# Kernel tuning notes

Hardware: AMD Instinct MI355X
Metric: run time of the kernel (lower is better)

Reference implementation:

```python
import jax, jax.numpy as jnp
from jax import lax
import numpy as np

D_MODEL = 2048
BATCH = 4
SEQ = 8192
DEPTH = 1
DEC_BATCH = 8
DEC_SEQ = 64
PAST_LEN = 2048

CHUNK = 64
EPS = 1e-6
M_EXPAND = 2
M_D_INNER = M_EXPAND * D_MODEL
M_HEAD_DIM = 64
M_N_HEADS = M_D_INNER // M_HEAD_DIM
M_N_GROUPS = 8
M_D_STATE = 128
M_D_CONV = 4
M_CONV_DIM = M_D_INNER + 2 * M_N_GROUPS * M_D_STATE
F_N_HEADS = 16
F_HEAD_DIM = 128
F_WIDTH = F_N_HEADS * F_HEAD_DIM
Q_BLOCK = 128
D_FF = 5504
FFN_CONV = 3
N_MOD = 6
IN_SIZES = (M_D_INNER, M_CONV_DIM, M_N_HEADS, F_WIDTH, F_WIDTH, F_WIDTH, F_N_HEADS, D_MODEL, D_MODEL)
IN_COLS = M_D_INNER + M_CONV_DIM + M_N_HEADS + 3 * F_WIDTH + F_N_HEADS + 2 * D_MODEL


def _rms(x):
    xf = x.astype(jnp.float32)
    return (xf * lax.rsqrt(jnp.mean(xf * xf, axis=-1, keepdims=True) + EPS)).astype(x.dtype)


def _split_cols(t, sizes):
    outs, off = [], 0
    for s in sizes:
        outs.append(t[..., off:off + s])
        off += s
    return outs


def _causal_dwconv(u, buf, w, b):
    width = w.shape[0]
    L = u.shape[1]
    up = jnp.concatenate([buf.astype(u.dtype), u], axis=1)
    y = b
    for j in range(width):
        y = y + up[:, j:j + L] * w[j]
    return y, up[:, L:]


def _ssd(x, dt, a, bm, cm, h0):
    bsz, L, H, P = x.shape
    G, N = bm.shape[2], bm.shape[3]
    Hg = H // G
    Q = min(CHUNK, L)
    nc = L // Q

    def to_chunks(t):
        return jnp.moveaxis(t.reshape((bsz, nc, Q) + t.shape[2:]), 1, 0)

    xs = (to_chunks(x.reshape(bsz, L, G, Hg, P)), to_chunks(dt.reshape(bsz, L, G, Hg)),
          to_chunks(bm), to_chunks(cm))
    causal = jnp.tril(jnp.ones((Q, Q), dtype=bool))
    a_g = a.astype(jnp.float32).reshape(G, Hg)

    def step(h, inp):
        xc, dtc, bc, cc = inp
        cum = jnp.cumsum(dtc.astype(jnp.float32) * a_g, axis=1)
        seg = cum[:, :, None] - cum[:, None, :]
        lmat = jnp.exp(jnp.where(causal[None, :, :, None, None], seg, -jnp.inf))
        xdt = xc * dtc[..., None]
        cb = jnp.einsum('bqgn,bsgn->bqsg', cc, bc)
        y = jnp.einsum('bqsg,bqsgh,bsghp->bqghp', cb, lmat, xdt)
        y = y + jnp.einsum('bqgn,bghpn->bqghp', cc, h) * jnp.exp(cum)[..., None]
        decay_end = jnp.exp(cum[:, -1:] - cum)
        h = h * jnp.exp(cum[:, -1])[..., None, None] + jnp.einsum('bsgn,bsgh,bsghp->bghpn', bc, decay_end, xdt)
        return h, y.astype(jnp.float32)

    h, ys = lax.scan(step, h0.astype(jnp.float32).reshape(bsz, G, Hg, P, N), xs)
    y = jnp.moveaxis(ys, 0, 1).reshape(bsz, L, H, P).astype(x.dtype)
    return y, h.reshape(bsz, H, P, N).astype(h0.dtype)


def _fox_attention(q, k, v, cum_q, cum_k, pos_q, pos_k):
    bsz, T, H, Dh = q.shape
    QB = min(Q_BLOCK, T)
    nb = T // QB
    scale = Dh ** -0.5
    ck = jnp.swapaxes(cum_k, 1, 2)

    def blocks(t):
        return jnp.moveaxis(t.reshape((bsz, nb, QB) + t.shape[2:]), 1, 0)

    def one(args):
        qi, cqi, pi = args
        s = jnp.einsum('bqhd,bkhd->bhqk', qi, k).astype(jnp.float32) * scale
        s = s + jnp.swapaxes(cqi, 1, 2)[..., None] - ck[:, :, None, :]
        mask = pos_k[None, :] <= pi[:, None]
        p = jax.nn.softmax(jnp.where(mask, s, -jnp.inf), axis=-1)
        return jnp.einsum('bhqk,bkhd->bqhd', p.astype(v.dtype), v)

    o = lax.map(one, (blocks(q), blocks(cum_q), pos_q.reshape(nb, QB)))
    return jnp.moveaxis(o, 0, 1).reshape(bsz, T, H, Dh)


def _layer(x, c, k_past, v_past, logf_past, ssm_h0, mconv_buf, ffn_buf, p):
    bsz, T, _ = x.shape
    p0 = k_past.shape[1]
    mod = jnp.einsum('bd,de->be', jax.nn.silu(c), p['w_ada']) + p['b_ada']
    sh1, sc1, g1, sh2, sc2, g2 = jnp.split(mod, N_MOD, axis=-1)
    h = _rms(x) * p['norm1_w'] * (1 + sc1[:, None]) + sh1[:, None]
    proj = jnp.einsum('btd,de->bte', h, p['w_in'])
    z, xbc, dt_raw, q, k, v, f_raw, gm_raw, gf_raw = _split_cols(proj, IN_SIZES)

    xbc, new_mconv = _causal_dwconv(xbc, mconv_buf, p['m_conv_w'], p['m_conv_b'])
    xbc = jax.nn.silu(xbc)
    xm, bm, cm = _split_cols(xbc, (M_D_INNER, M_N_GROUPS * M_D_STATE, M_N_GROUPS * M_D_STATE))
    xm = xm.reshape(bsz, T, M_N_HEADS, M_HEAD_DIM)
    dt = jax.nn.softplus(dt_raw + p['m_dt_bias'])
    a = -jnp.exp(p['m_a_log'])
    ym, new_h = _ssd(xm, dt, a, bm.reshape(bsz, T, M_N_GROUPS, M_D_STATE),
                     cm.reshape(bsz, T, M_N_GROUPS, M_D_STATE), ssm_h0)
    ym = (ym + xm * p['m_d'][:, None]).reshape(bsz, T, M_D_INNER) * jax.nn.silu(z)
    ym = _rms(ym.reshape(bsz, T, M_N_GROUPS, M_D_INNER // M_N_GROUPS)).reshape(bsz, T, M_D_INNER) * p['m_norm_w']
    ym = jnp.einsum('bte,ed->btd', ym, p['w_proj_m'])

    q = _rms(q.reshape(bsz, T, F_N_HEADS, F_HEAD_DIM)) * p['q_norm_w']
    k = _rms(k.reshape(bsz, T, F_N_HEADS, F_HEAD_DIM)) * p['k_norm_w']
    v = v.reshape(bsz, T, F_N_HEADS, F_HEAD_DIM)
    logf = jax.nn.log_sigmoid((f_raw + p['f_bias']).astype(jnp.float32))
    k_all = jnp.concatenate([k_past.astype(k.dtype), k], axis=1)
    v_all = jnp.concatenate([v_past.astype(v.dtype), v], axis=1)
    cum_all = jnp.cumsum(jnp.concatenate([logf_past.astype(jnp.float32), logf], axis=1), axis=1)
    pos_k = jnp.arange(p0 + T)
    yf = _fox_attention(q, k_all, v_all, cum_all[:, p0:], cum_all, p0 + jnp.arange(T), pos_k)
    yf = jnp.einsum('bte,ed->btd', yf.reshape(bsz, T, F_WIDTH), p['w_proj_f'])

    mix = jax.nn.sigmoid(gm_raw) * ym + jax.nn.sigmoid(gf_raw) * yf
    x = x + g1[:, None] * jnp.einsum('btd,de->bte', mix, p['w_out'])

    h2 = _rms(x) * p['norm2_w'] * (1 + sc2[:, None]) + sh2[:, None]
    u = jnp.einsum('btd,de->bte', h2, p['w_up'])
    u, new_ffn = _causal_dwconv(u, ffn_buf, p['ffn_conv_w'], p['ffn_conv_b'])
    ua, ub = _split_cols(u, (D_FF, D_FF))
    x = x + g2[:, None] * jnp.einsum('btf,fd->btd', jax.nn.silu(ua) * ub, p['w_down'])
    return x, k, v, logf.astype(x.dtype), new_h, new_mconv, new_ffn


def setup_inputs(seed: int = 0) -> dict:
    key = jax.random.key(seed)
    ks = iter(jax.random.split(key, 40))

    def nrm(shape, s=1.0):
        return s * jax.random.normal(next(ks), shape, jnp.float32)

    def uni(shape, lo, hi):
        return jax.random.uniform(next(ks), shape, jnp.float32, lo, hi)

    dt0 = jnp.exp(uni((DEPTH, M_N_HEADS), np.log(1e-3), np.log(1e-1)))
    return {
        "x_prompt": nrm((BATCH, SEQ, D_MODEL)),
        "x_sample": nrm((DEC_BATCH, DEC_SEQ, D_MODEL)),
        "c_prompt": nrm((BATCH, D_MODEL)),
        "c_sample": nrm((DEC_BATCH, D_MODEL)),
        "cache_fox_k": nrm((DEPTH, DEC_BATCH, PAST_LEN, F_N_HEADS, F_HEAD_DIM)),
        "cache_fox_v": nrm((DEPTH, DEC_BATCH, PAST_LEN, F_N_HEADS, F_HEAD_DIM)),
        "cache_fox_logf": jax.nn.log_sigmoid(2.0 + nrm((DEPTH, DEC_BATCH, PAST_LEN, F_N_HEADS))),
        "state_ssm": nrm((DEPTH, DEC_BATCH, M_N_HEADS, M_HEAD_DIM, M_D_STATE), 0.1),
        "state_mamba_conv": nrm((DEPTH, DEC_BATCH, M_D_CONV - 1, M_CONV_DIM)),
        "state_ffn_conv": nrm((DEPTH, DEC_BATCH, FFN_CONV - 1, 2 * D_FF)),
        "norm1_w": 1.0 + nrm((DEPTH, D_MODEL), 0.02),
        "norm2_w": 1.0 + nrm((DEPTH, D_MODEL), 0.02),
        "w_ada": nrm((DEPTH, D_MODEL, N_MOD * D_MODEL), 0.5 * D_MODEL ** -0.5),
        "b_ada": nrm((DEPTH, N_MOD * D_MODEL), 0.02),
        "w_in": nrm((DEPTH, D_MODEL, IN_COLS), D_MODEL ** -0.5),
        "m_conv_w": nrm((DEPTH, M_D_CONV, M_CONV_DIM), M_D_CONV ** -0.5),
        "m_conv_b": nrm((DEPTH, M_CONV_DIM), 0.02),
        "m_dt_bias": dt0 + jnp.log(-jnp.expm1(-dt0)),
        "m_a_log": jnp.log(uni((DEPTH, M_N_HEADS), 1.0, 16.0)),
        "m_d": 1.0 + nrm((DEPTH, M_N_HEADS), 0.02),
        "m_norm_w": 1.0 + nrm((DEPTH, M_D_INNER), 0.02),
        "f_bias": 2.0 + nrm((DEPTH, F_N_HEADS), 0.1),
        "q_norm_w": 1.0 + nrm((DEPTH, F_HEAD_DIM), 0.02),
        "k_norm_w": 1.0 + nrm((DEPTH, F_HEAD_DIM), 0.02),
        "w_proj_m": nrm((DEPTH, M_D_INNER, D_MODEL), M_D_INNER ** -0.5),
        "w_proj_f": nrm((DEPTH, F_WIDTH, D_MODEL), F_WIDTH ** -0.5),
        "w_out": nrm((DEPTH, D_MODEL, D_MODEL), D_MODEL ** -0.5),
        "w_up": nrm((DEPTH, D_MODEL, 2 * D_FF), D_MODEL ** -0.5),
        "ffn_conv_w": nrm((DEPTH, FFN_CONV, 2 * D_FF), FFN_CONV ** -0.5),
        "ffn_conv_b": nrm((DEPTH, 2 * D_FF), 0.02),
        "w_down": nrm((DEPTH, D_FF, D_MODEL), D_FF ** -0.5),
    }


def reference(x_prompt, x_sample, c_prompt, c_sample, cache_fox_k, cache_fox_v, cache_fox_logf,
              state_ssm, state_mamba_conv, state_ffn_conv, norm1_w, norm2_w, w_ada, b_ada, w_in,
              m_conv_w, m_conv_b, m_dt_bias, m_a_log, m_d, m_norm_w, f_bias, q_norm_w, k_norm_w,
              w_proj_m, w_proj_f, w_out, w_up, ffn_conv_w, ffn_conv_b, w_down):
    bp, dtp = x_prompt.shape[0], x_prompt.dtype
    xp, xs = x_prompt, x_sample
    outs_p = [[] for _ in range(6)]
# ... rest of the reference not shown
```

## Files before the change

kernel.hip:

```cpp
#include <hip/hip_runtime.h>
#include <hip/hip_cooperative_groups.h>
#include <hip/hip_bf16.h>
#include <cstdio>
#include <cstdint>
namespace cg = cooperative_groups;
namespace pg8 {
#define PG8_LAS __attribute__((address_space(3)))
typedef unsigned short bf16_t;
typedef short bf16x8 __attribute__((ext_vector_type(8)));
typedef float f32x4 __attribute__((ext_vector_type(4)));
typedef unsigned u32x4 __attribute__((ext_vector_type(4)));
constexpr int BM = 256, BK = 64, HALF = 128, HTB = HALF * BK * 2  , STAGE_BYTES = 8 * HTB, NXCD = 8, WGM = 8;

__host__ __device__ __forceinline__ int lds_byte(int r, int c) { const int st = (r >> 4) * 2 + (c >> 5), rr = r & 15, cc = c & 31, ob = rr * 64 + cc * 2; return st * 1024 + (ob ^ (((ob >> 9) & 1) << 5)); }
__host__ __device__ __forceinline__ void stage_rc(int b, int& R, int& C) { const int st = b / 1024, sb = b % 1024, swz = sb ^ (((sb >> 9) & 1) << 5); R = (st >> 1) * 16 + swz / 64; C = (st & 1) * 32 + (swz % 64) / 2; }
__host__ __device__ __forceinline__ int perm32(int rho) { const int n = rho >> 4, i = rho & 15; return 8 * (i >> 2) + 4 * n + (i & 3); }

struct Unit { int pm, pn; };
struct Gemm { const bf16_t* A; const bf16_t* Bt; int M, N, K; };

struct StaticOrder {
    int nM, nN, nwg, G, c;
    __host__ __device__ void init(int M, int N, int G_, int c_) { nM = M / BM; nN = N / BM; nwg = nM * nN; G = G_; c = c_; }
    __host__ __device__ bool next(int i, Unit& u) const {
// ... 499 lines not shown
    for (int j = 0; j < 4; ++j) { const int n = (lane >> 3) + 8 * j; const float* s = scr + (8 * c) * 33 + n;
        if (n0 + n < N) { const int row = (MAP == 1) ? map_in(n0 + n) : (MAP == 2) ? map_up(n0 + n) : (n0 + n);
            u32x4 o; o.x = pk2(s[0 * 33], s[1 * 33]); o.y = pk2(s[2 * 33], s[3 * 33]); o.z = pk2(s[4 * 33], s[5 * 33]); o.w = pk2(s[6 * 33], s[7 * 33]);
            *(u32x4*)(WT + (size_t)row * K + k0 + 8 * c) = o; } }
    asm volatile("s_waitcnt lgkmcnt(0)" ::: "memory");
}
__device__ __forceinline__ void phase_prep(KPrm p, const Ctx cx, unsigned char* lds) {
    const int tid = cx.tid, lane = tid & 63, wid = tid >> 6, G = cx.G;
    unsigned char* ws = p->ws;
    {
        float* scr = (float*)(lds + wid * 8448);
        const int gw = cx.bid * 8 + wid, NGW = G * 8;
        constexpr int I_IN = 32 * 643, I_PM = 64 * 64, I_PF = 32 * 64, I_OUT = 32 * 64, I_UP = 32 * 344, I_DN = 86 * 64;
        constexpr int NIT = I_IN + I_PM + I_PF + I_OUT + I_UP + I_DN;
        for (int it = gw; it < NIT; it += NGW) {
            int r = it;
            if (r < I_IN) { tr_item<1>(p->in[I_WIN], DM, NIN, (u16*)(ws + W_WIN), scr, r, lane); continue; } r -= I_IN;
            if (r < I_PM) { tr_item<0>(p->in[I_WPM], DI, DM, (u16*)(ws + W_WPM), scr, r, lane); continue; } r -= I_PM;
            if (r < I_PF) { tr_item<0>(p->in[I_WPF], DM, DM, (u16*)(ws + W_WPF), scr, r, lane); continue; } r -= I_PF;
            if (r < I_OUT) { tr_item<0>(p->in[I_WOUT], DM, DM, (u16*)(ws + W_WOUT), scr, r, lane); continue; } r -= I_OUT;
            if (r < I_UP) { tr_item<2>(p->in[I_WUP], DM, DFF2, (u16*)(ws + W_WUP), scr, r, lane); continue; } r -= I_UP;
            tr_item<0>(p->in[I_WDN], DFF, DM, (u16*)(ws + W_WDN), scr, r, lane);
        }
    }
    __syncthreads();
    {
        float* sl = (float*)lds;
        float* red = (float*)(lds + 12 * 2048 * 4);
        for (int e = tid; e < 12 * 2048; e += 512) { const int b = e >> 11, i = e & 2047; const float cv = (b < 4) ? p->in[I_CP][b * 2048 + i] : p->in[I_CS][(b - 4) * 2048 + i]; sl[e] = siluf_(cv); }
        __syncthreads();
        const float* wada = p->in[I_WADA]; float* mod = (float*)(ws + W_MOD);
        const int col = tid & 31, part = tid >> 5;
        for (int item = cx.bid; item < NMOD / 32; item += G) {
            float acc[12];
#pragma unroll
            for (int b = 0; b < 12; ++b) acc[b] = 0.f;
            const float* wp = wada + (size_t)(part * 128) * NMOD + item * 32 + col;
#pragma unroll 4
            for (int d = 0; d < 128; ++d) { const float w = wp[(size_t)d * NMOD];
#pragma unroll
                for (int b = 0; b < 12; ++b) acc[b] += sl[b * 2048 + part * 128 + d] * w; }
#pragma unroll
            for (int b = 0; b < 12; ++b) red[(part * 12 + b) * 32 + col] = acc[b];
            __syncthreads();
            if (tid < 384) { const int b = tid >> 5; float s = p->in[I_BADA][item * 32 + col];
#pragma unroll
                for (int q = 0; q < 16; ++q) s += red[(q * 12 + b) * 32 + col];
                mod[b * NMOD + item * 32 + col] = s; }
            __syncthreads();
        }
    }
    {
        u16* Ks = (u16*)p->out; u16* Vs = Ks + (size_t)NBS * SKVS * DM;
        const size_t tot8 = (size_t)NBS * PAST * DM / 8, gt = (size_t)cx.bid * 512 + tid, GT = (size_t)G * 512;
        for (size_t i = gt; i < 2 * tot8; i += GT) { const int which = i >= tot8; const size_t j = i - (which ? tot8 : 0);
            const size_t sb = j / ((size_t)PAST * 256), rem = j % ((size_t)PAST * 256), row = rem >> 8, c8 = rem & 255;
            const float* src = p->in[which ? I_CV : I_CK] + ((sb * PAST + row) * DM + c8 * 8);
            const f32x4 a = *(const f32x4*)src, b = *(const f32x4*)(src + 4);
            u32x4 o; o.x = pk2(a[0], a[1]); o.y = pk2(a[2], a[3]); o.z = pk2(b[0], b[1]); o.w = pk2(b[2], b[3]);
            *(u32x4*)((which ? Vs : Ks) + ((sb * SKVS + row) * DM + c8 * 8)) = o; }
    }
}
__device__ __forceinline__ void phase_norm(KPrm p, const Ctx cx, int which) {
    const int tid = cx.tid, lane = tid & 63, wid = tid >> 6;
    const int gw = cx.bid * 8 + wid, NGW = cx.G * 8;
    const float* mod = (const float*)(p->ws + W_MOD); u16* H = (u16*)(p->ws + W_H);
    const float* nw = p->in[which ? I_N2W : I_N1W];
    const int osh = which ? 6144 : 0, osc = which ? 8192 : 2048;
    for (int row = gw; row < M; row += NGW) {
        const float* xr = which ? (p->out + (size_t)row * DM) : ((row < MP) ? p->in[I_XP] + (size_t)row * DM : p->in[I_XS] + (size_t)(row - MP) * DM);
        const float* mr = mod + (size_t)mod_row(row) * NMOD;
        f32x4 v[8]; float ss = 0.f;
#pragma unroll
        for (int j = 0; j < 8; ++j) { v[j] = ((const f32x4*)xr)[lane + 64 * j]; ss += (v[j][0] * v[j][0] + v[j][1] * v[j][1]) + (v[j][2] * v[j][2] + v[j][3] * v[j][3]); }
        const float rs = rsqrtf(wave_sum(ss) * (1.f / DM) + EPS);
#pragma unroll
        for (int j = 0; j < 8; ++j) { const int col = 4 * (lane + 64 * j);
            const f32x4 w = *(const f32x4*)(nw + col), sc = *(const f32x4*)(mr + osc + col), sh = *(const f32x4*)(mr + osh + col);
            const f32x4 o = v[j] * rs * w * (sc + 1.f) + sh;
            u32x2 q; q.x = pk2(o[0], o[1]); q.y = pk2(o[2], o[3]);
            *(u32x2*)(H + (size_t)row * DM + col) = q; }
    }
}
constexpr int SXP = 72, SNP = 136, SYP = 68;
constexpr int L_XT = 0, L_CN = L_XT + 64 * SXP * 2, L_BN = L_CN + 64 * SNP * 2, L_BWT = L_BN + 64 * SNP * 2, L_MS = L_BWT + 128 * SXP * 2, L_HS = L_MS + 64 * SXP * 2,
              L_YS = L_HS + 64 * SNP * 2, L_DT = L_YS + 64 * SYP * 4, L_CUM = L_DT + 256, L_SSD_END = L_CUM + 256;
static_assert(L_SSD_END <= 131072, "ssd lds");
__device__ __forceinline__ u32x4 ssd_raw8(const u16* rp, const float* hp, int seqpos, bool smp) {
    if (seqpos >= 0) return *(const u32x4*)rp;
    u32x4 o = {0u, 0u, 0u, 0u};
    if (smp) { const float* s = hp; const f32x4 a = *(const f32x4*)s, b = *(const f32x4*)(s + 4);
        o.x = pk2(a[0], a[1]); o.y = pk2(a[2], a[3]); o.z = pk2(b[0], b[1]); o.w = pk2(b[2], b[3]); }
    return o;
}
__device__ __forceinline__ void phase_ssd(KPrm p, const Ctx cx, unsigned char* lds) {
    const int tid = cx.tid, lane = tid & 63, wid = tid >> 6, quad = lane >> 4, l15 = lane & 15;
    u16* XT = (u16*)(lds + L_XT); u16* CN = (u16*)(lds + L_CN); u16* BN = (u16*)(lds + L_BN); u16* BWT = (u16*)(lds + L_BWT);
    u16* MSm = (u16*)(lds + L_MS); u16* HS = (u16*)(lds + L_HS); float* YS = (float*)(lds + L_YS); float* DT = (float*)(lds + L_DT); float* CUM = (float*)(lds + L_CUM);
    const u16* XBC = (const u16*)(p->ws + W_XBC); u16* Z = (u16*)(p->ws + W_Z); const float* SM = (const float*)(p->ws + W_SMALL);
    const float* cw = p->in[I_MCW]; const float* cb = p->in[I_MCB];
    const int cg8 = tid & 31, tq = tid >> 5, cgx = tid & 7, tx = tid >> 3;
    const int pb = wid >> 1;
    for (int ch = cx.bid; ch < 256 + 512; ch += cx.G) {
        const bool smp = ch >= 256; int b, hd, nc; long rowbase;
        if (!smp) { b = ch >> 6; hd = ch & 63; nc = TP / 64; rowbase = (long)b * TP; } else { const int su = ch - 256; b = su >> 6; hd = su & 63; nc = 1; rowbase = MP + (long)b * TS; }
        const int g = hd >> 3;
        const float a_h = -__expf(p->in[I_ALOG][hd]), dtb = p->in[I_DTB][hd], Dh = p->in[I_MD][hd];
        const int bccol = (cg8 < 16) ? (4096 + g * 128 + cg8 * 8) : (5120 + g * 128 + (cg8 - 16) * 8);
        const int xcol = hd * 64 + cgx * 8;
        const float* hist = p->in[I_MCV] + (size_t)b * 3 * CD;
        f32x4 st[4];
        const int st_off = (pb * 16 + quad * 4) * 128 + (4 * (wid & 1)) * 16 + l15, hs_off = (pb * 16 + quad * 4) * SNP + (4 * (wid & 1)) * 16 + l15;
        { const float* sin_ = p->in[I_SSM] + ((size_t)b * 64 + hd) * 64 * 128 + st_off;
#pragma unroll
          for (int i = 0; i < 4; ++i)
#pragma unroll
            for (int j = 0; j < 4; ++j) st[i][j] = smp ? sin_[j * 128 + i * 16] : 0.f; }
        __syncthreads();
        { u16* hp_ = HS + hs_off;
#pragma unroll
          for (int i = 0; i < 4; ++i)
#pragma unroll
            for (int j = 0; j < 4; ++j) hp_[j * SNP + i * 16] = f2bf(st[i][j]); }
        u32x4 rbc[7], rx[4], zn; float dtr = 0.f;
#define SSD_LOADS(cc, FIRST) do { const int t0_ = (cc) * 64; \
            const u16* pb_ = XBC + (rowbase + t0_ + 4 * tq - 3) * (long)CD + bccol; const u16* px_ = XBC + (rowbase + t0_ + tx - 3) * (long)CD + xcol; \
            const float* hb_ = hist + (4 * tq) * CD + bccol; const float* hx_ = hist + tx * CD + xcol;     \
            asm volatile("" : "+v"(pb_), "+v"(px_), "+v"(hb_), "+v"(hx_));     \
            _Pragma("unroll") for (int i = 0; i < 7; ++i) rbc[i] = (FIRST) ? ssd_raw8(pb_ + i * CD, hb_ + i * CD, 4 * tq - 3 + i, smp) : *(const u32x4*)(pb_ + i * CD); \
            _Pragma("unroll") for (int i = 0; i < 4; ++i) rx[i] = (FIRST) ? ssd_raw8(px_ + i * CD, hx_ + i * CD, tx - 3 + i, smp) : *(const u32x4*)(px_ + i * CD); \
            zn = *(const u32x4*)(Z + (size_t)(rowbase + t0_ + tx) * DI + xcol); \
            if (wid == 0) dtr = SM[(size_t)(rowbase + t0_ + lane) * 256 + hd]; } while (0)
        SSD_LOADS(0, true);
        for (int c = 0; c < nc; ++c) {
            const long r0 = rowbase + (long)c * 64;
            const u32x4 zw = zn;
            if (wid == 0) {
                const float dr = dtr + dtb; const float dtv = dr > 20.f ? dr : log1pf(__expf(dr));
                float x = dtv * a_h;
#pragma unroll
                for (int o = 1; o < 64; o <<= 1) { const float y = __shfl_up(x, o); if (lane >= o) x += y; }
                DT[lane] = dtv; CUM[lane] = x;
            }
            __syncthreads();
            const float cum_end = CUM[63];
            {
                float wbc[4][8], bbc[8];
#pragma unroll
                for (int j = 0; j < 4; ++j) { const f32x4 a0 = *(const f32x4*)(cw + j * CD + bccol), a1 = *(const f32x4*)(cw + j * CD + bccol + 4);
#pragma unroll
                    for (int e = 0; e < 4; ++e) { wbc[j][e] = a0[e]; wbc[j][4 + e] = a1[e]; } }
                { const f32x4 a0 = *(const f32x4*)(cb + bccol), a1 = *(const f32x4*)(cb + bccol + 4);
#pragma unroll
                  for (int e = 0; e < 4; ++e) { bbc[e] = a0[e]; bbc[4 + e] = a1[e]; } }
                float vb[4][8];
#pragma unroll
                for (int ii = 0; ii < 4; ++ii)
#pragma unroll
                    for (int e = 0; e < 8; ++e) { float s = bbc[e];
#pragma unroll
                        for (int j = 0; j < 4; ++j) s += wbc[j][e] * bfel(rbc[ii + j], e);
                        vb[ii][e] = siluf_(s); }
                u16* NAT = (cg8 < 16) ? BN : CN; const int nc0 = (cg8 & 15) * 8;
#pragma unroll
                for (int ii = 0; ii < 4; ++ii) *(u32x4*)(NAT + (4 * tq + ii) * SNP + nc0) = pack8f(vb[ii]);
                if (cg8 < 16) {
                    float wg[4];
#pragma unroll
                    for (int ii = 0; ii < 4; ++ii) { const int t = 4 * tq + ii; wg[ii] = DT[t] * __expf(cum_end - CUM[t]); }
#pragma unroll
                    for (int e = 0; e < 8; ++e) { u32x2 q; q.x = pk2(vb[0][e] * wg[0], vb[1][e] * wg[1]); q.y = pk2(vb[2][e] * wg[2], vb[3][e] * wg[3]);
                        *(u32x2*)(BWT + (nc0 + e) * SXP + 4 * tq) = q; }
                }
            }
            float wx[4][8], bx[8];
#pragma unroll
            for (int j = 0; j < 4; ++j) { const f32x4 c0 = *(const f32x4*)(cw + j * CD + xcol), c1 = *(const f32x4*)(cw + j * CD + xcol + 4);
#pragma unroll
                for (int e = 0; e < 4; ++e) { wx[j][e] = c0[e]; wx[j][4 + e] = c1[e]; } }
            { const f32x4 c0 = *(const f32x4*)(cb + xcol), c1 = *(const f32x4*)(cb + xcol + 4);
#pragma unroll
              for (int e = 0; e < 4; ++e) { bx[e] = c0[e]; bx[4 + e] = c1[e]; } }
            float xv[8];
#pragma unroll
            for (int e = 0; e < 8; ++e) { float s = bx[e];
#pragma unroll
                for (int j = 0; j < 4; ++j) s += wx[j][e] * bfel(rx[j], e);
                xv[e] = siluf_(s); XT[(cgx * 8 + e) * SXP + tx] = f2bf(xv[e]); }
            __syncthreads();
            if (c + 1 < nc) SSD_LOADS(c + 1, false);
            {
                const int ti = wid >> 1;
#pragma unroll
                for (int s2 = 0; s2 < 2; ++s2) { const int si = 2 * (wid & 1) + s2; f32x4 gacc = {0.f, 0.f, 0.f, 0.f};
                    if (si <= ti) {
#pragma unroll
                        for (int kk = 0; kk < 4; ++kk) { const bf16x8 av = *(const bf16x8*)(CN + (ti * 16 + l15) * SNP + kk * 32 + quad * 8), bv = *(const bf16x8*)(BN + (si * 16 + l15) * SNP + kk * 32 + quad * 8);
                            gacc = __builtin_amdgcn_mfma_f32_16x16x32_bf16(av, bv, gacc, 0, 0, 0); } }
                    const int s = si * 16 + l15; const float cs = CUM[s], ds = DT[s];
#pragma unroll
                    for (int j = 0; j < 4; ++j) { const int t = ti * 16 + quad * 4 + j; const float val = (s <= t) ? gacc[j] * __expf(CUM[t] - cs) * ds : 0.f; MSm[t * SXP + s] = f2bf(val); } }
            }
            __syncthreads();
            {
                const int ti = wid >> 1;
#pragma unroll
                for (int p2 = 0; p2 < 2; ++p2) { const int pi = 2 * (wid & 1) + p2; f32x4 y = {0.f, 0.f, 0.f, 0.f};
#pragma unroll
                    for (int kk = 0; kk < 4; ++kk) { const bf16x8 av = *(const bf16x8*)(CN + (ti * 16 + l15) * SNP + kk * 32 + quad * 8), bv = *(const bf16x8*)(HS + (pi * 16 + l15) * SNP + kk * 32 + quad * 8);
                        y = __builtin_amdgcn_mfma_f32_16x16x32_bf16(av, bv, y, 0, 0, 0); }
#pragma unroll
                    for (int j = 0; j < 4; ++j) y[j] *= __expf(CUM[ti * 16 + quad * 4 + j]);
#pragma unroll
                    for (int kk = 0; kk < 2; ++kk) { const bf16x8 av = *(const bf16x8*)(MSm + (ti * 16 + l15) * SXP + kk * 32 + quad * 8), bv = *(const bf16x8*)(XT + (pi * 16 + l15) * SXP + kk * 32 + quad * 8);
                        y = __builtin_amdgcn_mfma_f32_16x16x32_bf16(av, bv, y, 0, 0, 0); }
#pragma unroll
                    for (int j = 0; j < 4; ++j) YS[(ti * 16 + quad * 4 + j) * SYP + pi * 16 + l15] = y[j]; }
                const float dec = __expf(cum_end);
#pragma unroll
                for (int i = 0; i < 4; ++i) { const int nb = 4 * (wid & 1) + i; st[i] = st[i] * dec;
#pragma unroll
                    for (int kk = 0; kk < 2; ++kk) { const bf16x8 av = *(const bf16x8*)(XT + (pb * 16 + l15) * SXP + kk * 32 + quad * 8), bv = *(const bf16x8*)(BWT + (nb * 16 + l15) * SXP + kk * 32 + quad * 8);
                        st[i] = __builtin_amdgcn_mfma_f32_16x16x32_bf16(av, bv, st[i], 0, 0, 0); } }
            }
            __syncthreads();
            { u16* hp_ = HS + hs_off;
#pragma unroll
              for (int i = 0; i < 4; ++i)
#pragma unroll
                for (int j = 0; j < 4; ++j) hp_[j * SNP + i * 16] = f2bf(st[i][j]); }
            {
                const f32x4 y0 = *(const f32x4*)(YS + tx * SYP + cgx * 8), y1 = *(const f32x4*)(YS + tx * SYP + cgx * 8 + 4);
                float zf[8], o[8]; unpack8(zw, zf);
#pragma unroll
                for (int e = 0; e < 8; ++e) { const float yv = (e < 4 ? y0[e & 3] : y1[e & 3]) + Dh * xv[e]; o[e] = yv * siluf_(zf[e]); }
                *(u32x4*)(Z + (size_t)(r0 + tx) * DI + xcol) = pack8f(o);
            }
        }
#undef SSD_LOADS
        float* so = p->out + (smp ? O_SSMS : O_SSMP) + ((size_t)b * 64 + hd) * 64 * 128 + st_off;
#pragma unroll
        for (int i = 0; i < 4; ++i)
#pragma unroll
            for (int j = 0; j < 4; ++j) so[j * 128 + i * 16] = st[i][j];
        __syncthreads();
    }
}
__device__ __forceinline__ float logsig_(float f) { return fminf(f, 0.f) - log1pf(__expf(-fabsf(f))); }
__device__ __forceinline__ void phase_gn(KPrm p, const Ctx cx) {
    const int tid = cx.tid, lane = tid & 63, wid = tid >> 6;
    const int gw = cx.bid * 8 + wid, NGW = cx.G * 8;
    const float* SM = (const float*)(p->ws + W_SMALL);
    if (gw < 192) {
        if (gw < 64) { const int b = gw >> 4, h = gw & 15; const float fb = p->in[I_FB][h];
            float* bias = (float*)(p->ws + W_BIASP) + (size_t)(b * 16 + h) * TP; float* lo = p->out + O_LFP;
            const int tb = lane * 128; float s = 0.f;
            for (int i = 0; i < 128; ++i) s += logsig_(SM[(size_t)(b * TP + tb + i) * 256 + 64 + h] + fb);
            float inc = s;
#pragma unroll
            for (int o = 1; o < 64; o <<= 1) { const float y = __shfl_up(inc, o); if (lane >= o) inc += y; }
            float run = inc - s;
            for (int i = 0; i < 128; ++i) { const float lf = logsig_(SM[(size_t)(b * TP + tb + i) * 256 + 64 + h] + fb); run += lf;
                lo[(size_t)(b * TP + tb + i) * 16 + h] = lf; bias[tb + i] = -run * LOG2E; }
        } else { const int u = gw - 64, sb = u >> 4, h = u & 15; const float fb = p->in[I_FB][h];
            float* bias = (float*)(p->ws + W_BIASS) + (size_t)(sb * 16 + h) * SKVS; float* lo = p->out + O_LFS;
            const int tb = lane * 33; float s = 0.f;
            for (int i = 0; i < 33; ++i) { const int pos = tb + i;
                s += (pos < PAST) ? p->in[I_CLF][(size_t)(sb * PAST + pos) * 16 + h] : logsig_(SM[(size_t)(MP + sb * TS + pos - PAST) * 256 + 64 + h] + fb); }
            float inc = s;
#pragma unroll
            for (int o = 1; o < 64; o <<= 1) { const float y = __shfl_up(inc, o); if (lane >= o) inc += y; }
            float run = inc - s;
            for (int i = 0; i < 33; ++i) { const int pos = tb + i; float lf;
// ... 65 lines not shown
typedef att::BlockRef<att::bf16, att::bf16> ARef;
__device__ __forceinline__ ARef att_ref(KPrm p, const Ctx cx, int i, int nbp, int& skv) {
    const int G = cx.G, bid = (cx.G % 8 == 0) ? (cx.bid % 8) * (cx.G / 8) + cx.bid / 8 : cx.bid; ARef r;
    att::bf16* Qb = (att::bf16*)(p->ws + W_Q); const att::bf16* Kb = (const att::bf16*)(p->ws + W_K); const att::bf16* Vb = (const att::bf16*)(p->ws + W_V);
    if (i < nbp) { const int L = bid + (i >> 1) * G, bh = L >> 4, x = L & 15, qb = (i & 1) ? 31 - x : x, b = bh >> 4, h = bh & 15;
        const size_t rq = ((size_t)b * TP + (size_t)qb * 256) * DM + h * 128, rk = (size_t)b * TP * DM + h * 128;
        r.Q = Qb + rq; r.O = Qb + rq; r.K = Kb + rk; r.V = Vb + rk; r.Bs = (const float*)(p->ws + W_BIASP) + (size_t)bh * TP; r.P0 = qb * 256; r.nvalid = 256; skv = TP;
    } else { const int su = bid + (i - nbp) * G, sb = su >> 4, h = su & 15;
        const att::bf16* Ks = (const att::bf16*)p->out; const att::bf16* Vs = Ks + (size_t)NBS * SKVS * DM;
        const size_t rq = ((size_t)MP + (size_t)sb * TS) * DM + h * 128, rk = (size_t)sb * SKVS * DM + h * 128;
        r.Q = Qb + rq; r.O = Qb + rq; r.K = Ks + rk; r.V = Vs + rk; r.Bs = (const float*)(p->ws + W_BIASS) + (size_t)su * SKVS; r.P0 = PAST; r.nvalid = TS; skv = SKVS; }
    return r;
}
__device__ __forceinline__ void phase_att(KPrm p, const Ctx cx, char* lds) {
    const int G = cx.G, bid = (cx.G % 8 == 0) ? (cx.bid % 8) * (cx.G / 8) + cx.bid / 8 : cx.bid;
    const int nip = (bid < 1024) ? (1024 - bid + G - 1) / G : 0, nbp = 2 * nip, nbs = (bid < 128) ? (128 - bid + G - 1) / G : 0, nb = nbp + nbs;
    if (nb == 0) return;
    const int W = 1 << 30;
    int skv, skvn; ARef cur = att_ref(p, cx, 0, nbp, skv);
    att::Seam<att::bf16> S;
    att::causal_swa_prime<att::bf16, att::bf16>(cur, W, lds, S, cx.tid);
    for (int i = 0; i < nb; ++i) {
        const bool last = (i + 1 == nb);
        ARef nxt = cur; skvn = skv; if (!last) nxt = att_ref(p, cx, i + 1, nbp, skvn);
        att::causal_swa_block<att::bf16, att::bf16>(cur, nxt, skv, W, lds, S, cx.tid);
        cur = nxt; skv = skvn;
    }
}
__device__ __forceinline__ void phase_cv(KPrm p, const Ctx cx, int half) {
    const int tid = cx.tid;
    const u16* U = (const u16*)(p->ws + W_U); u16* Gb = (u16*)(p->ws + W_G); u16* HALO = (u16*)(p->ws + W_HALO);
    const float* cw = p->in[I_FCW]; const float* cb = p->in[I_FCB];
    const int row_lo = half ? HALF_ROWS : 0;
    constexpr int NCG = DFF / 8, RB = 16, NRB = HALF_ROWS / RB;
    const long gt = (long)cx.bid * 512 + tid, GT = (long)cx.G * 512;
    for (long it = gt; it < (long)NCG * NRB; it += GT) {
        const int cgi = (int)(it % NCG), rb = (int)(it / NCG); const int f0 = cgi * 8, r0 = row_lo + rb * RB;
        const int ca = (f0 >> 7) * 256 + (f0 & 127), cbb = ca + 128;
        float wa[3][8], wb[3][8], ba[8], bb[8];
#pragma unroll
        for (int k = 0; k < 3; ++k) { const f32x4 a0 = *(const f32x4*)(cw + k * DFF2 + f0), a1 = *(const f32x4*)(cw + k * DFF2 + f0 + 4), b0 = *(const f32x4*)(cw + k * DFF2 + DFF + f0), b1 = *(const f32x4*)(cw + k * DFF2 + DFF + f0 + 4);
#pragma unroll
            for (int e = 0; e < 4; ++e) { wa[k][e] = a0[e]; wa[k][4 + e] = a1[e]; wb[k][e] = b0[e]; wb[k][4 + e] = b1[e]; } }
        { const f32x4 a0 = *(const f32x4*)(cb + f0), a1 = *(const f32x4*)(cb + f0 + 4), b0 = *(const f32x4*)(cb + DFF + f0), b1 = *(const f32x4*)(cb + DFF + f0 + 4);
#pragma unroll
          for (int e = 0; e < 4; ++e) { ba[e] = a0[e]; ba[4 + e] = a1[e]; bb[e] = b0[e]; bb[4 + e] = b1[e]; } }
        float ha[2][8], hb[2][8];
        const bool smp = r0 >= MP; const int tb = smp ? ((r0 - MP) & 63) : (r0 & (TP - 1));
        if (tb == 0) {
            if (smp) { const float* s = p->in[I_FCV] + (size_t)((r0 - MP) >> 6) * 2 * DFF2;
#pragma unroll
                for (int k = 0; k < 2; ++k)
#pragma unroll
                    for (int e = 0; e < 8; ++e) { ha[k][e] = s[k * DFF2 + f0 + e]; hb[k][e] = s[k * DFF2 + DFF + f0 + e]; }
            } else {
#pragma unroll
                for (int k = 0; k < 2; ++k)
#pragma unroll
                    for (int e = 0; e < 8; ++e) { ha[k][e] = 0.f; hb[k][e] = 0.f; } }
        } else if (half && rb == 0) {
#pragma unroll
            for (int k = 0; k < 2; ++k) { unpack8(*(const u32x4*)(HALO + (size_t)k * DFF2 + ca), ha[k]); unpack8(*(const u32x4*)(HALO + (size_t)k * DFF2 + cbb), hb[k]); }
        } else {
#pragma unroll
            for (int k = 0; k < 2; ++k) { const size_t ro = (size_t)(r0 - row_lo - 2 + k) * DFF2; unpack8(*(const u32x4*)(U + ro + ca), ha[k]); unpack8(*(const u32x4*)(U + ro + cbb), hb[k]); }
        }
#pragma unroll 4
        for (int i = 0; i < RB; ++i) { const int r = r0 + i; const size_t ro = (size_t)(r - row_lo) * DFF2;
            const u32x4 uaw = *(const u32x4*)(U + ro + ca), ubw = *(const u32x4*)(U + ro + cbb);
            float ua[8], ub[8], o[8]; unpack8(uaw, ua); unpack8(ubw, ub);
#pragma unroll
            for (int e = 0; e < 8; ++e) { const float va = ba[e] + wa[0][e] * ha[0][e] + wa[1][e] * ha[1][e] + wa[2][e] * ua[e], vb = bb[e] + wb[0][e] * hb[0][e] + wb[1][e] * hb[1][e] + wb[2][e] * ub[e];
                o[e] = siluf_(va) * vb; ha[0][e] = ha[1][e]; ha[1][e] = ua[e]; hb[0][e] = hb[1][e]; hb[1][e] = ub[e]; }
            *(u32x4*)(Gb + (size_t)r * DFF + f0) = pack8f(o);
            const int tpos = (r >= MP) ? ((r - MP) & 63) : (r & (TP - 1)), tlen = (r >= MP) ? TS : TP;
            if (tpos >= tlen - 2) { float* fo = (r >= MP) ? p->out + O_FCS + ((size_t)((r - MP) >> 6) * 2 + (tpos - (tlen - 2))) * DFF2 : p->out + O_FCP + ((size_t)(r >> 13) * 2 + (tpos - (tlen - 2))) * DFF2;
#pragma unroll
                for (int e = 0; e < 8; ++e) { fo[f0 + e] = ua[e]; fo[DFF + f0 + e] = ub[e]; } }
            if (!half && r >= HALF_ROWS - 2) { *(u32x4*)(HALO + (size_t)(r - (HALF_ROWS - 2)) * DFF2 + ca) = uaw; *(u32x4*)(HALO + (size_t)(r - (HALF_ROWS - 2)) * DFF2 + cbb) = ubw; }
        }
    }
}
constexpr int LDS_TOTAL = 147456;
enum { PH_PREP = 0, PH_N1, PH_G1A, PH_SSD, PH_GN, PH_G1B, PH_G2, PH_G1C, PH_QK, PH_ATT, PH_G3, PH_G4, PH_N2, PH_G5A, PH_CVA, PH_G5B, PH_CVB, PH_G6, PH_COUNT };
__device__ __forceinline__ void run_gemms(KPrm p, const Ctx cx, unsigned char* lds, const int first, const int last, cg::grid_group& grid) {
#pragma unroll 1
    for (int ph = first; ph <= last; ++ph) {
        unsigned char* ws = p->ws;
        pg8::Gemm g; Epi E;
        g.A = (const u16*)(ws + W_H); g.Bt = nullptr; g.M = M; g.N = DM; g.K = DM;
        E.mode = 0; E.d0 = E.d1 = E.d2 = nullptr; E.t1 = E.t2 = 1 << 20; E.p0 = E.p1 = E.p2 = 0; E.f32seg2 = 0;
        E.xp = p->in[I_XP]; E.xs = p->in[I_XS]; E.y = p->out; E.mod = (const float*)(ws + W_MOD); E.gbuf = (u16*)(ws + W_GM); E.gf = (const u16*)(ws + W_GF);
        switch (ph) {
        case PH_G1A: g.Bt = (const u16*)(ws + W_WIN); g.N = 41 * 256;
            E.d0 = (u16*)(ws + W_XBC); E.p0 = CD; E.t1 = 24; E.d1 = (u16*)(ws + W_Z); E.p1 = DI; E.t2 = 40; E.d2 = (u16*)(ws + W_SMALL); E.p2 = 256; E.f32seg2 = 1; break;
        case PH_G1B: g.Bt = (const u16*)(ws + W_WIN) + (size_t)10496 * DM; g.N = 16 * 256;
            E.d0 = (u16*)(ws + W_GM); E.p0 = DM; E.t1 = 8; E.d1 = (u16*)(ws + W_GF); E.p1 = DM; break;
        case PH_G2: g.A = (const u16*)(ws + W_Z); g.Bt = (const u16*)(ws + W_WPM); g.K = DI; E.mode = 1; break;
        case PH_G1C: g.Bt = (const u16*)(ws + W_WIN) + (size_t)14592 * DM; g.N = 24 * 256;
            E.d0 = (u16*)(ws + W_Q); E.p0 = DM; E.t1 = 8; E.d1 = (u16*)(ws + W_K); E.p1 = DM; E.t2 = 16; E.d2 = (u16*)(ws + W_V); E.p2 = DM; break;
        case PH_G3: g.A = (const u16*)(ws + W_Q); g.Bt = (const u16*)(ws + W_WPF); E.mode = 2; break;
        case PH_G4: g.A = (const u16*)(ws + W_GM); g.Bt = (const u16*)(ws + W_WOUT); E.mode = 3; break;
        case PH_G5A: g.Bt = (const u16*)(ws + W_WUP); g.M = HALF_ROWS; g.N = DFF2; E.d0 = (u16*)(ws + W_U); E.p0 = DFF2; break;
        case PH_G5B: g.A = (const u16*)(ws + W_H) + (size_t)HALF_ROWS * DM; g.Bt = (const u16*)(ws + W_WUP); g.M = HALF_ROWS; g.N = DFF2; E.d0 = (u16*)(ws + W_U); E.p0 = DFF2; break;
        default:   g.A = (const u16*)(ws + W_G); g.Bt = (const u16*)(ws + W_WDN); g.K = DFF; E.mode = 5; break;
        }
        pg8::StaticOrder S; S.init(g.M, g.N, cx.G, cx.bid);
        pg8::gemm_phase<Epi, pg8::StaticOrder, true, true>((PG8_LAS unsigned char*)lds, g, S, E, cx.tid);
        if (ph < last) grid.sync();
    }
}
#define PH_BEGIN() Ctx cx; { int t_ = threadIdx.x; asm volatile("" : "+v"(t_)); int b_ = blockIdx.x, g_ = gridDim.x; asm volatile("" : "+s"(b_), "+s"(g_)); cx.tid = t_; cx.bid = b_; cx.G = g_; } \
    KPrm p = (KPrm)__builtin_amdgcn_kernarg_segment_ptr(); asm volatile("" : "+s"(p))
#ifdef ONLY_PH
#define PH_ON(k) ((k) == ONLY_PH)
#else
#define PH_ON(k) true
#endif
__global__ void __launch_bounds__(512, 2) mega_fwd(Prm prm_unused) {
    extern __shared__ __attribute__((aligned(16))) unsigned char lds[];
    cg::grid_group grid = cg::this_grid();
    if (PH_ON(PH_PREP)) { PH_BEGIN(); phase_prep(p, cx, lds); } grid.sync();
    if (PH_ON(PH_N1)) { PH_BEGIN(); phase_norm(p, cx, 0); } grid.sync();
    if (PH_ON(PH_G1A)) { PH_BEGIN(); run_gemms(p, cx, lds, PH_G1A, PH_G1A, grid); } grid.sync();
    if (PH_ON(PH_SSD)) { PH_BEGIN(); phase_ssd(p, cx, lds); } grid.sync();
    if (PH_ON(PH_GN)) { PH_BEGIN(); phase_gn(p, cx); } grid.sync();
    if (PH_ON(PH_G1B)) { PH_BEGIN(); run_gemms(p, cx, lds, PH_G1B, PH_G1C, grid); } grid.sync();
    if (PH_ON(PH_QK)) { PH_BEGIN(); phase_qk(p, cx); } grid.sync();
    if (PH_ON(PH_ATT)) { PH_BEGIN(); phase_att(p, cx, (char*)lds); } grid.sync();
    if (PH_ON(PH_G3)) { PH_BEGIN(); run_gemms(p, cx, lds, PH_G3, PH_G4, grid); } grid.sync();
    if (PH_ON(PH_N2)) { PH_BEGIN(); phase_norm(p, cx, 1); } grid.sync();
    if (PH_ON(PH_G5A)) { PH_BEGIN(); run_gemms(p, cx, lds, PH_G5A, PH_G5A, grid); } grid.sync();
    if (PH_ON(PH_CVA)) { PH_BEGIN(); phase_cv(p, cx, 0); } grid.sync();
    if (PH_ON(PH_G5B)) { PH_BEGIN(); run_gemms(p, cx, lds, PH_G5B, PH_G5B, grid); } grid.sync();
    if (PH_ON(PH_CVB)) { PH_BEGIN(); phase_cv(p, cx, 1); } grid.sync();
    if (PH_ON(PH_G6)) { PH_BEGIN(); run_gemms(p, cx, lds, PH_G6, PH_G6, grid); }
}

extern "C" void kernel_launch(void* const* d_in, const int* in_sizes, int n_in, void* d_out, int out_size, void* d_ws, size_t ws_size, hipStream_t stream) {
    static int grid = 0;
    if (grid == 0) {
        if (n_in != 31 || (size_t)out_size != O_END || ws_size < 1024 * MiB) { fprintf(stderr, "kernel_launch: unexpected sizes n_in %d out %d ws %zu\n", n_in, out_size, ws_size); }
        int dev = 0, cus = 0, per_cu = 0;
        hipGetDevice(&dev); hipDeviceGetAttribute(&cus, hipDeviceAttributeMultiprocessorCount, dev);
        hipFuncSetAttribute((const void*)mega_fwd, hipFuncAttributeMaxDynamicSharedMemorySize, LDS_TOTAL);
        hipOccupancyMaxActiveBlocksPerMultiprocessor(&per_cu, (const void*)mega_fwd, 512, LDS_TOTAL);
        (void)hipGetLastError();
        if (per_cu < 1) per_cu = 1;
        grid = cus;
    }
    Prm prm{};
    for (int i = 0; i < 31; ++i) prm.in[i] = (const float*)d_in[i];
    prm.out = (float*)d_out; prm.ws = (unsigned char*)d_ws;
    void* args[] = {&prm};
    hipError_t e = hipLaunchCooperativeKernel((const void*)mega_fwd, dim3(grid), dim3(512), args, LDS_TOTAL, stream);
    if (e != hipSuccess) fprintf(stderr, "cooperative launch failed: %s (grid %d)\n", hipGetErrorString(e), grid);
}
```

Before: 9.948 ms.

## Split Mamba causal conv into a separate grid phase before the SSD scan

```diff
diff --git a/kernel.hip b/kernel.hip
--- a/kernel.hip
+++ b/kernel.hip
@@ -605,23 +605,55 @@
             *(u32x2*)(H + (size_t)row * DM + col) = q; }
     }
 }
+__device__ __forceinline__ void phase_conv(KPrm p, const Ctx cx) {
+    const u16* XBC = (const u16*)(p->ws + W_XBC); u16* ACT = (u16*)(p->out + O_KP);
+    const float* cw = p->in[I_MCW]; const float* cb = p->in[I_MCB];
+    constexpr int NCG = CD / 8, RB = 16, NRB = M / RB;
+    const long gt = (long)cx.bid * 512 + cx.tid, GT = (long)cx.G * 512;
+    for (long it = gt; it < (long)NCG * NRB; it += GT) {
+        const int cgi = (int)(it % NCG), rb = (int)(it / NCG), c0 = cgi * 8, r0 = rb * RB;
+        float w[4][8], bs[8];
+#pragma unroll
+        for (int j = 0; j < 4; ++j) { const f32x4 a0 = *(const f32x4*)(cw + j * CD + c0), a1 = *(const f32x4*)(cw + j * CD + c0 + 4);
+#pragma unroll
+            for (int e = 0; e < 4; ++e) { w[j][e] = a0[e]; w[j][4 + e] = a1[e]; } }
+        { const f32x4 a0 = *(const f32x4*)(cb + c0), a1 = *(const f32x4*)(cb + c0 + 4);
+#pragma unroll
+          for (int e = 0; e < 4; ++e) { bs[e] = a0[e]; bs[4 + e] = a1[e]; } }
+        float h[3][8];
+        const bool smp = r0 >= MP; const int tb = smp ? ((r0 - MP) & 63) : (r0 & (TP - 1));
+        if (tb == 0) {
+            if (smp) { const float* s = p->in[I_MCV] + (size_t)((r0 - MP) >> 6) * 3 * CD + c0;
+#pragma unroll
+                for (int k = 0; k < 3; ++k)
+#pragma unroll
+                    for (int e = 0; e < 8; ++e) h[k][e] = s[k * CD + e];
+            } else {
+#pragma unroll
+                for (int k = 0; k < 3; ++k)
+#pragma unroll
+                    for (int e = 0; e < 8; ++e) h[k][e] = 0.f; }
+        } else {
+#pragma unroll
+            for (int k = 0; k < 3; ++k) unpack8(*(const u32x4*)(XBC + (size_t)(r0 - 3 + k) * CD + c0), h[k]);
+        }
+#pragma unroll 4
+        for (int i = 0; i < RB; ++i) { float u[8], o[8]; unpack8(*(const u32x4*)(XBC + (size_t)(r0 + i) * CD + c0), u);
+#pragma unroll
+            for (int e = 0; e < 8; ++e) { const float v = bs[e] + w[0][e] * h[0][e] + w[1][e] * h[1][e] + w[2][e] * h[2][e] + w[3][e] * u[e];
+                o[e] = siluf_(v); h[0][e] = h[1][e]; h[1][e] = h[2][e]; h[2][e] = u[e]; }
+            *(u32x4*)(ACT + (size_t)(r0 + i) * CD + c0) = pack8f(o); }
+    }
+}
 constexpr int SXP = 72, SNP = 136, SYP = 68;
 constexpr int L_XT = 0, L_CN = L_XT + 64 * SXP * 2, L_BN = L_CN + 64 * SNP * 2, L_BWT = L_BN + 64 * SNP * 2, L_MS = L_BWT + 128 * SXP * 2, L_HS = L_MS + 64 * SXP * 2,
               L_YS = L_HS + 64 * SNP * 2, L_DT = L_YS + 64 * SYP * 4, L_CUM = L_DT + 256, L_SSD_END = L_CUM + 256;
 static_assert(L_SSD_END <= 131072, "ssd lds");
-__device__ __forceinline__ u32x4 ssd_raw8(const u16* rp, const float* hp, int seqpos, bool smp) {
-    if (seqpos >= 0) return *(const u32x4*)rp;
-    u32x4 o = {0u, 0u, 0u, 0u};
-    if (smp) { const float* s = hp; const f32x4 a = *(const f32x4*)s, b = *(const f32x4*)(s + 4);
-        o.x = pk2(a[0], a[1]); o.y = pk2(a[2], a[3]); o.z = pk2(b[0], b[1]); o.w = pk2(b[2], b[3]); }
-    return o;
-}
 __device__ __forceinline__ void phase_ssd(KPrm p, const Ctx cx, unsigned char* lds) {
     const int tid = cx.tid, lane = tid & 63, wid = tid >> 6, quad = lane >> 4, l15 = lane & 15;
     u16* XT = (u16*)(lds + L_XT); u16* CN = (u16*)(lds + L_CN); u16* BN = (u16*)(lds + L_BN); u16* BWT = (u16*)(lds + L_BWT);
     u16* MSm = (u16*)(lds + L_MS); u16* HS = (u16*)(lds + L_HS); float* YS = (float*)(lds + L_YS); float* DT = (float*)(lds + L_DT); float* CUM = (float*)(lds + L_CUM);
-    const u16* XBC = (const u16*)(p->ws + W_XBC); u16* Z = (u16*)(p->ws + W_Z); const float* SM = (const float*)(p->ws + W_SMALL);
-    const float* cw = p->in[I_MCW]; const float* cb = p->in[I_MCB];
+    const u16* XBC = (const u16*)(p->out + O_KP);     u16* Z = (u16*)(p->ws + W_Z); const float* SM = (const float*)(p->ws + W_SMALL);
     const int cg8 = tid & 31, tq = tid >> 5, cgx = tid & 7, tx = tid >> 3;
     const int pb = wid >> 1;
     for (int ch = cx.bid; ch < 256 + 512; ch += cx.G) {
@@ -631,7 +663,6 @@
         const float a_h = -__expf(p->in[I_ALOG][hd]), dtb = p->in[I_DTB][hd], Dh = p->in[I_MD][hd];
         const int bccol = (cg8 < 16) ? (4096 + g * 128 + cg8 * 8) : (5120 + g * 128 + (cg8 - 16) * 8);
         const int xcol = hd * 64 + cgx * 8;
-        const float* hist = p->in[I_MCV] + (size_t)b * 3 * CD;
         f32x4 st[4];
         const int st_off = (pb * 16 + quad * 4) * 128 + (4 * (wid & 1)) * 16 + l15, hs_off = (pb * 16 + quad * 4) * SNP + (4 * (wid & 1)) * 16 + l15;
         { const float* sin_ = p->in[I_SSM] + ((size_t)b * 64 + hd) * 64 * 128 + st_off;
@@ -645,16 +676,15 @@
           for (int i = 0; i < 4; ++i)
 #pragma unroll
             for (int j = 0; j < 4; ++j) hp_[j * SNP + i * 16] = f2bf(st[i][j]); }
-        u32x4 rbc[7], rx[4], zn; float dtr = 0.f;
-#define SSD_LOADS(cc, FIRST) do { const int t0_ = (cc) * 64; \
-            const u16* pb_ = XBC + (rowbase + t0_ + 4 * tq - 3) * (long)CD + bccol; const u16* px_ = XBC + (rowbase + t0_ + tx - 3) * (long)CD + xcol; \
-            const float* hb_ = hist + (4 * tq) * CD + bccol; const float* hx_ = hist + tx * CD + xcol;     \
-            asm volatile("" : "+v"(pb_), "+v"(px_), "+v"(hb_), "+v"(hx_));     \
-            _Pragma("unroll") for (int i = 0; i < 7; ++i) rbc[i] = (FIRST) ? ssd_raw8(pb_ + i * CD, hb_ + i * CD, 4 * tq - 3 + i, smp) : *(const u32x4*)(pb_ + i * CD); \
-            _Pragma("unroll") for (int i = 0; i < 4; ++i) rx[i] = (FIRST) ? ssd_raw8(px_ + i * CD, hx_ + i * CD, tx - 3 + i, smp) : *(const u32x4*)(px_ + i * CD); \
+        u32x4 rbc[4], rx, zn; float dtr = 0.f;
+#define SSD_LOADS(cc) do { const int t0_ = (cc) * 64; \
+            const u16* pb_ = XBC + (rowbase + t0_ + 4 * tq) * (long)CD + bccol; const u16* px_ = XBC + (rowbase + t0_ + tx) * (long)CD + xcol; \
+            asm volatile("" : "+v"(pb_), "+v"(px_));     \
+            _Pragma("unroll") for (int i = 0; i < 4; ++i) rbc[i] = *(const u32x4*)(pb_ + i * CD); \
+            rx = *(const u32x4*)px_; \
             zn = *(const u32x4*)(Z + (size_t)(rowbase + t0_ + tx) * DI + xcol); \
             if (wid == 0) dtr = SM[(size_t)(rowbase + t0_ + lane) * 256 + hd]; } while (0)
-        SSD_LOADS(0, true);
+        SSD_LOADS(0);
         for (int c = 0; c < nc; ++c) {
             const long r0 = rowbase + (long)c * 64;
             const u32x4 zw = zn;
@@ -668,50 +698,23 @@
             __syncthreads();
             const float cum_end = CUM[63];
             {
-                float wbc[4][8], bbc[8];
-#pragma unroll
-                for (int j = 0; j < 4; ++j) { const f32x4 a0 = *(const f32x4*)(cw + j * CD + bccol), a1 = *(const f32x4*)(cw + j * CD + bccol + 4);
-#pragma unroll
-                    for (int e = 0; e < 4; ++e) { wbc[j][e] = a0[e]; wbc[j][4 + e] = a1[e]; } }
-                { const f32x4 a0 = *(const f32x4*)(cb + bccol), a1 = *(const f32x4*)(cb + bccol + 4);
-#pragma unroll
-                  for (int e = 0; e < 4; ++e) { bbc[e] = a0[e]; bbc[4 + e] = a1[e]; } }
-                float vb[4][8];
-#pragma unroll
-                for (int ii = 0; ii < 4; ++ii)
-#pragma unroll
-                    for (int e = 0; e < 8; ++e) { float s = bbc[e];
-#pragma unroll
-                        for (int j = 0; j < 4; ++j) s += wbc[j][e] * bfel(rbc[ii + j], e);
-                        vb[ii][e] = siluf_(s); }
                 u16* NAT = (cg8 < 16) ? BN : CN; const int nc0 = (cg8 & 15) * 8;
 #pragma unroll
-                for (int ii = 0; ii < 4; ++ii) *(u32x4*)(NAT + (4 * tq + ii) * SNP + nc0) = pack8f(vb[ii]);
+                for (int ii = 0; ii < 4; ++ii) *(u32x4*)(NAT + (4 * tq + ii) * SNP + nc0) = rbc[ii];
                 if (cg8 < 16) {
                     float wg[4];
 #pragma unroll
                     for (int ii = 0; ii < 4; ++ii) { const int t = 4 * tq + ii; wg[ii] = DT[t] * __expf(cum_end - CUM[t]); }
 #pragma unroll
-                    for (int e = 0; e < 8; ++e) { u32x2 q; q.x = pk2(vb[0][e] * wg[0], vb[1][e] * wg[1]); q.y = pk2(vb[2][e] * wg[2], vb[3][e] * wg[3]);
+                    for (int e = 0; e < 8; ++e) { u32x2 q; q.x = pk2(bfel(rbc[0], e) * wg[0], bfel(rbc[1], e) * wg[1]); q.y = pk2(bfel(rbc[2], e) * wg[2], bfel(rbc[3], e) * wg[3]);
                         *(u32x2*)(BWT + (nc0 + e) * SXP + 4 * tq) = q; }
                 }
             }
-            float wx[4][8], bx[8];
-#pragma unroll
-            for (int j = 0; j < 4; ++j) { const f32x4 c0 = *(const f32x4*)(cw + j * CD + xcol), c1 = *(const f32x4*)(cw + j * CD + xcol + 4);
-#pragma unroll
-                for (int e = 0; e < 4; ++e) { wx[j][e] = c0[e]; wx[j][4 + e] = c1[e]; } }
-            { const f32x4 c0 = *(const f32x4*)(cb + xcol), c1 = *(const f32x4*)(cb + xcol + 4);
-#pragma unroll
-              for (int e = 0; e < 4; ++e) { bx[e] = c0[e]; bx[4 + e] = c1[e]; } }
-            float xv[8];
-#pragma unroll
-            for (int e = 0; e < 8; ++e) { float s = bx[e];
-#pragma unroll
-                for (int j = 0; j < 4; ++j) s += wx[j][e] * bfel(rx[j], e);
-                xv[e] = siluf_(s); XT[(cgx * 8 + e) * SXP + tx] = f2bf(xv[e]); }
+            float xv[8]; unpack8(rx, xv);
+#pragma unroll
+            for (int e = 0; e < 8; ++e) XT[(cgx * 8 + e) * SXP + tx] = (u16)((e & 1) ? (rx[e >> 1] >> 16) : (rx[e >> 1] & 0xffffu));
             __syncthreads();
-            if (c + 1 < nc) SSD_LOADS(c + 1, false);
+            if (c + 1 < nc) SSD_LOADS(c + 1);
             {
                 const int ti = wid >> 1;
 #pragma unroll
@@ -943,6 +946,7 @@
     }
 }
 constexpr int LDS_TOTAL = 147456;
+enum { PH_CONV = 100 };
 enum { PH_PREP = 0, PH_N1, PH_G1A, PH_SSD, PH_GN, PH_G1B, PH_G2, PH_G1C, PH_QK, PH_ATT, PH_G3, PH_G4, PH_N2, PH_G5A, PH_CVA, PH_G5B, PH_CVB, PH_G6, PH_COUNT };
 __device__ __forceinline__ void run_gemms(KPrm p, const Ctx cx, unsigned char* lds, const int first, const int last, cg::grid_group& grid) {
 #pragma unroll 1
@@ -981,14 +985,34 @@
 __global__ void __launch_bounds__(512, 2) mega_fwd(Prm prm_unused) {
     extern __shared__ __attribute__((aligned(16))) unsigned char lds[];
     cg::grid_group grid = cg::this_grid();
+#ifndef EXP
+#define EXP 0
+#endif
     if (PH_ON(PH_PREP)) { PH_BEGIN(); phase_prep(p, cx, lds); } grid.sync();
+#if EXP == 3
+    { PH_BEGIN(); phase_prep(p, cx, lds); } grid.sync();
+#endif
     if (PH_ON(PH_N1)) { PH_BEGIN(); phase_norm(p, cx, 0); } grid.sync();
     if (PH_ON(PH_G1A)) { PH_BEGIN(); run_gemms(p, cx, lds, PH_G1A, PH_G1A, grid); } grid.sync();
+#if EXP == 1
+    { PH_BEGIN(); run_gemms(p, cx, lds, PH_G1A, PH_G1A, grid); } grid.sync();
+#endif
+    if (PH_ON(PH_CONV)) { PH_BEGIN(); phase_conv(p, cx); } grid.sync();
     if (PH_ON(PH_SSD)) { PH_BEGIN(); phase_ssd(p, cx, lds); } grid.sync();
+#if EXP == 2
+    { PH_BEGIN(); run_gemms(p, cx, lds, PH_G1A, PH_G1A, grid); } grid.sync();
+    { PH_BEGIN(); phase_conv(p, cx); } grid.sync();
+    { PH_BEGIN(); phase_ssd(p, cx, lds); } grid.sync();
+#endif
     if (PH_ON(PH_GN)) { PH_BEGIN(); phase_gn(p, cx); } grid.sync();
     if (PH_ON(PH_G1B)) { PH_BEGIN(); run_gemms(p, cx, lds, PH_G1B, PH_G1C, grid); } grid.sync();
     if (PH_ON(PH_QK)) { PH_BEGIN(); phase_qk(p, cx); } grid.sync();
     if (PH_ON(PH_ATT)) { PH_BEGIN(); phase_att(p, cx, (char*)lds); } grid.sync();
+#if EXP == 4
+    { PH_BEGIN(); run_gemms(p, cx, lds, PH_G1C, PH_G1C, grid); } grid.sync();
+    { PH_BEGIN(); phase_qk(p, cx); } grid.sync();
+    { PH_BEGIN(); phase_att(p, cx, (char*)lds); } grid.sync();
+#endif
     if (PH_ON(PH_G3)) { PH_BEGIN(); run_gemms(p, cx, lds, PH_G3, PH_G4, grid); } grid.sync();
     if (PH_ON(PH_N2)) { PH_BEGIN(); phase_norm(p, cx, 1); } grid.sync();
     if (PH_ON(PH_G5A)) { PH_BEGIN(); run_gemms(p, cx, lds, PH_G5A, PH_G5A, grid); } grid.sync();
```

New measurement: 9.727 ms. 2.2% less time.
